# Performance work log

Measured on AMD Instinct MI355X. Metric: run time of the kernel, lower is better.

## Reference

```python
import jax
import jax.numpy as jnp
from jax import lax
import numpy as np

D_MODEL = 1024
BATCH = 2
SEQ = 8192
DEPTH = 4
DEC_BATCH = 8
DEC_SEQ = 16
PAST_LEN = 2048

CHUNK = 64
QBLOCK = 128
RMS_EPS = 1e-6
NEG_BIG = -1e30

RWKV_HEADS = 8
RWKV_HEAD_DIM = 64
RWKV_WIDTH = RWKV_HEADS * RWKV_HEAD_DIM
DECAY_LORA = 64
AAA_LORA = 64
RWKV_SHIFT_WIDTH = 3 * RWKV_WIDTH + DECAY_LORA + AAA_LORA
GN_EPS = 64e-5

MLA_HEADS = 8
MLA_NOPE = 64
MLA_ROPE = 32
MLA_V = 64
MLA_Q_LORA = 384
MLA_KV_LORA = 256
MLA_WIDTH = MLA_HEADS * MLA_V
ROPE_THETA = 10000.0

SB_HEADS = 8
SB_HEAD_DIM = 64
SB_WIDTH = SB_HEADS * SB_HEAD_DIM

N_BRANCH = 3
IN_SIZES = (RWKV_SHIFT_WIDTH, RWKV_WIDTH, MLA_Q_LORA, MLA_KV_LORA, MLA_ROPE, MLA_WIDTH,
            SB_WIDTH, SB_WIDTH, SB_WIDTH, SB_WIDTH, N_BRANCH * D_MODEL)
D_IN = (RWKV_SHIFT_WIDTH + RWKV_WIDTH + MLA_Q_LORA + MLA_KV_LORA + MLA_ROPE + MLA_WIDTH
        + 4 * SB_WIDTH + N_BRANCH * D_MODEL)
RWKV_SIZES = (RWKV_WIDTH, RWKV_WIDTH, RWKV_WIDTH, DECAY_LORA, AAA_LORA)


def _split(x, sizes):
    return jnp.split(x, np.cumsum(sizes)[:-1].tolist(), axis=-1)


def rms_norm(x, g, eps=RMS_EPS):
    xf = x.astype(jnp.float32)
    return xf * lax.rsqrt(jnp.mean(xf * xf, axis=-1, keepdims=True) + eps) * g.astype(jnp.float32)


def rope(x, pos):
    half = MLA_ROPE // 2
    inv = ROPE_THETA ** (-jnp.arange(half, dtype=jnp.float32) / half)
    ang = pos.astype(jnp.float32)[..., None] * inv
    cos, sin = jnp.cos(ang), jnp.sin(ang)
    x1, x2 = x[..., :half], x[..., half:]
    return jnp.concatenate([x1 * cos - x2 * sin, x1 * sin + x2 * cos], axis=-1)


def sweep_queries(fn, q, q_pos):
    T = q.shape[1]
    if T <= QBLOCK or T % QBLOCK:
        return fn(q, q_pos)
    nb = T // QBLOCK
    qb = jnp.moveaxis(q.reshape(q.shape[0], nb, QBLOCK, *q.shape[2:]), 1, 0)
    pb = q_pos.reshape(nb, QBLOCK)
    ob = lax.map(lambda args: fn(args[0], args[1]), (qb, pb))
    return jnp.moveaxis(ob, 0, 1).reshape(q.shape[0], T, *ob.shape[3:])


def chunk_softmax_attn(q, k, v, q_pos, k_pos):
    s = jnp.einsum('bqhd,bshd->bhqs', q, k).astype(jnp.float32) * (q.shape[-1] ** -0.5)
    mask = (k_pos // CHUNK)[None, :] <= (q_pos // CHUNK)[:, None]
    p = jax.nn.softmax(jnp.where(mask, s, NEG_BIG), axis=-1)
    return jnp.einsum('bhqs,bshd->bqhd', p, v.astype(jnp.float32))


def stick_breaking_attn(q, k, v, q_pos, k_pos):
    z = jnp.einsum('bqhd,bshd->bhqs', q, k).astype(jnp.float32) * (q.shape[-1] ** -0.5)
    mask = k_pos[None, :] < q_pos[:, None]
    log_1mb = jnp.where(mask, jax.nn.log_sigmoid(-z), 0.0)
    suffix = lax.cumsum(log_1mb, axis=3, reverse=True) - log_1mb
    a = jnp.where(mask, jnp.exp(jax.nn.log_sigmoid(z) + suffix), 0.0)
    return jnp.einsum('bhqs,bshd->bqhd', a, v.astype(jnp.float32))


def rwkv7_branch(p_shift, past_shift, S0, P, l):
    B, T, _ = p_shift.shape
    H, N = RWKV_HEADS, RWKV_HEAD_DIM
    prev = jnp.concatenate([past_shift.astype(p_shift.dtype), p_shift[:, :-1]], axis=1)
    xs = p_shift + (prev - p_shift) * P['rwkv_mu'][l]
    r, k, v, wd, ad = _split(xs, RWKV_SIZES)
    w_log = -jax.nn.softplus(-(P['rwkv_w0'][l] + jnp.tanh(wd) @ P['rwkv_w_up'][l])) - 0.5
    a = jax.nn.sigmoid(P['rwkv_a0'][l] + ad @ P['rwkv_a_up'][l])
    hd = lambda t: t.astype(jnp.float32).reshape(B, T, H, N)
    r, k, v, a = hd(r), hd(k), hd(v), hd(a)
    decay = jnp.exp(-jnp.exp(hd(w_log)))
    kk = k * P['rwkv_k_k'][l].reshape(H, N)
    kk = kk / jnp.maximum(jnp.sqrt(jnp.sum(kk * kk, axis=-1, keepdims=True)), 1e-12)
    k = k * (1.0 + (a - 1.0) * P['rwkv_k_a'][l].reshape(H, N))

    def step(S, inp):
        r_t, w_t, k_t, v_t, kk_t, a_t = inp
        sa = jnp.einsum('bhij,bhj->bhi', S, -kk_t)
        S = (S * w_t[:, :, None, :] + sa[..., :, None] * (kk_t * a_t)[..., None, :]
             + v_t[..., :, None] * k_t[..., None, :])
        return S, jnp.einsum('bhij,bhj->bhi', S, r_t)

    S_fin, ys = lax.scan(step, S0.astype(jnp.float32),
                         tuple(jnp.moveaxis(t, 1, 0) for t in (r, decay, k, v, kk, a)))
    y = jnp.moveaxis(ys, 0, 1)
    mu = jnp.mean(y, axis=-1, keepdims=True)
    var = jnp.mean(jnp.square(y - mu), axis=-1, keepdims=True)
    y = ((y - mu) * lax.rsqrt(var + GN_EPS)).reshape(B, T, RWKV_WIDTH) * P['rwkv_gn_g'][l] + P['rwkv_gn_b'][l]
    bonus = jnp.sum(r * k * P['rwkv_r_k'][l].reshape(H, N), axis=-1, keepdims=True) * v
    return y + bonus.reshape(B, T, RWKV_WIDTH), S_fin, p_shift[:, -1:]


def mla_branch(cq_raw, ckv_raw, kr_raw, past_ckv, past_kr, q_pos, k_pos, P, l):
    B, T, _ = cq_raw.shape
    q = (rms_norm(cq_raw, P['mla_q_norm'][l]) @ P['mla_w_uq'][l]).reshape(B, T, MLA_HEADS, MLA_NOPE + MLA_ROPE)
    q_nope = rms_norm(q[..., :MLA_NOPE], P['mla_qn_nope'][l])
    q_rope = rope(rms_norm(q[..., MLA_NOPE:], P['mla_qn_rope'][l]), q_pos[:, None])
    c_kv = rms_norm(ckv_raw, P['mla_kv_norm'][l])
    k_rope = rope(rms_norm(kr_raw, P['mla_kn_rope'][l]), q_pos)
    ckv_all = jnp.concatenate([past_ckv, c_kv], axis=1)
    kr_all = jnp.concatenate([past_kr, k_rope], axis=1)
    S = ckv_all.shape[1]
    kv = (ckv_all @ P['mla_w_ukv'][l]).reshape(B, S, MLA_HEADS, MLA_NOPE + MLA_V)
    k_nope = rms_norm(kv[..., :MLA_NOPE], P['mla_kn_nope'][l])
    v = kv[..., MLA_NOPE:]
    k = jnp.concatenate([k_nope, jnp.broadcast_to(kr_all[:, :, None, :].astype(jnp.float32),
                                                  (B, S, MLA_HEADS, MLA_ROPE))], axis=-1)
    qf = jnp.concatenate([q_nope, q_rope], axis=-1)
    o = sweep_queries(lambda qb, pb: chunk_softmax_attn(qb, k, v, pb, k_pos), qf, q_pos)
    return o.reshape(B, T, MLA_WIDTH), c_kv, k_rope


def sb_branch(q_raw, k_raw, v_raw, past_k, past_v, q_pos, k_pos):
    B, T, _ = q_raw.shape
    q = q_raw.reshape(B, T, SB_HEADS, SB_HEAD_DIM)
    k_new = k_raw.reshape(B, T, SB_HEADS, SB_HEAD_DIM)
    v_new = v_raw.reshape(B, T, SB_HEADS, SB_HEAD_DIM)
    k_all = jnp.concatenate([past_k, k_new], axis=1)
    v_all = jnp.concatenate([past_v, v_new], axis=1)
    o = sweep_queries(lambda qb, pb: stick_breaking_attn(qb, k_all, v_all, pb, k_pos), q, q_pos)
    return o.reshape(B, T, SB_WIDTH), k_new, v_new


def layer(x, c, q_pos, past, P, l):
    S0, shift0, ckv0, kr0, k0, v0 = past
    past_len = ckv0.shape[1]
    k_pos = jnp.concatenate([jnp.arange(past_len, dtype=jnp.int32), q_pos])
    mod = jax.nn.silu(c.astype(jnp.float32)) @ P['w_ada'][l] + P['b_ada'][l]
    shift, scale, gate = jnp.split(mod[:, None, :], 3, axis=-1)
    h = rms_norm(x, P['norm_g'][l]) * (1.0 + scale) + shift
    proj = h @ P['w_in'][l]
    pr, zA, cq, ckv, kr, zB, sq, sk, sv, zC, gates = _split(proj, IN_SIZES)
    yA, S1, shift1 = rwkv7_branch(pr, shift0, S0, P, l)
    yB, ckv1, kr1 = mla_branch(cq, ckv, kr, ckv0, kr0, q_pos, k_pos, P, l)
    yC, k1, v1 = sb_branch(sq, sk, sv, k0, v0, q_pos, k_pos)
    gA, gB, gC = jnp.split(jax.nn.sigmoid(gates), 3, axis=-1)
    merged = (gA * ((yA * jax.nn.silu(zA)) @ P['w_br_rwkv'][l])
              + gB * ((yB * jax.nn.silu(zB)) @ P['w_br_mla'][l])
              + gC * ((yC * jax.nn.silu(zC)) @ P['w_br_sb'][l]))
    x = x + gate * (merged @ P['w_out'][l])
    return x, (S1, shift1, ckv1, kr1, k1, v1)


def trunk(x, c, q_pos, pasts, P):
    new = []
    for l in range(DEPTH):
        x, st = layer(x, c, q_pos, pasts[l], P, l)
        new.append(st)
    stacked = [jnp.stack([st[i] for st in new], axis=0) for i in range(6)]
    return x, stacked


def setup_inputs(seed: int = 0) -> dict:
    key = jax.random.key(seed)
    ks = iter(jax.random.split(key, 48))
    f32 = jnp.float32

    def nrm(shape, scale=1.0):
        return jax.random.normal(next(ks), shape, f32) * scale

    def gain(shape):
        return 1.0 + nrm(shape, 0.05)

    D, L = D_MODEL, DEPTH
    return {
        'x_prompt': nrm((BATCH, SEQ, D)),
        'x_sample': nrm((DEC_BATCH, DEC_SEQ, D)),
        'state_rwkv_wkv': nrm((L, DEC_BATCH, RWKV_HEADS, RWKV_HEAD_DIM, RWKV_HEAD_DIM), 0.5),
        'state_rwkv_shift': nrm((L, DEC_BATCH, 1, RWKV_SHIFT_WIDTH)),
        'cache_mla_ckv': nrm((L, DEC_BATCH, PAST_LEN, MLA_KV_LORA)),
        'cache_mla_krope': nrm((L, DEC_BATCH, PAST_LEN, MLA_ROPE)),
        'cache_sb_k': nrm((L, DEC_BATCH, PAST_LEN, SB_HEADS, SB_HEAD_DIM)),
        'cache_sb_v': nrm((L, DEC_BATCH, PAST_LEN, SB_HEADS, SB_HEAD_DIM)),
        'c_prompt': nrm((BATCH, D)),
        'c_sample': nrm((DEC_BATCH, D)),
        'w_ada': nrm((L, D, 3 * D), 0.5 * D ** -0.5),
        'b_ada': nrm((L, 3 * D), 0.02),
        'norm_g': gain((L, D)),
        'w_in': nrm((L, D, D_IN), D ** -0.5),
        'rwkv_mu': jax.random.uniform(next(ks), (L, RWKV_SHIFT_WIDTH), f32),
        'rwkv_w0': nrm((L, RWKV_WIDTH), 0.5),
        'rwkv_w_up': nrm((L, DECAY_LORA, RWKV_WIDTH), 0.5 * DECAY_LORA ** -0.5),
        'rwkv_a0': nrm((L, RWKV_WIDTH), 0.5),
        'rwkv_a_up': nrm((L, AAA_LORA, RWKV_WIDTH), 0.5 * AAA_LORA ** -0.5),
        'rwkv_k_k': 0.85 + nrm((L, RWKV_WIDTH), 0.05),
        'rwkv_k_a': gain((L, RWKV_WIDTH)),
        'rwkv_r_k': nrm((L, RWKV_WIDTH), 0.1),
        'rwkv_gn_g': gain((L, RWKV_WIDTH)),
        'rwkv_gn_b': nrm((L, RWKV_WIDTH), 0.02),
        'w_br_rwkv': nrm((L, RWKV_WIDTH, D), RWKV_WIDTH ** -0.5),
        'mla_q_norm': gain((L, MLA_Q_LORA)),
        'mla_w_uq': nrm((L, MLA_Q_LORA, MLA_HEADS * (MLA_NOPE + MLA_ROPE)), MLA_Q_LORA ** -0.5),
        'mla_kv_norm': gain((L, MLA_KV_LORA)),
        'mla_w_ukv': nrm((L, MLA_KV_LORA, MLA_HEADS * (MLA_NOPE + MLA_V)), MLA_KV_LORA ** -0.5),
# ... rest of the reference not shown
```

## Files before the change

### kernel.hip

```cpp
#include <hip/hip_runtime.h>
#include <hip/hip_cooperative_groups.h>
#include <cstdio>
namespace cg = cooperative_groups;

#ifndef MULTI
#define MULTI 0
#endif

typedef unsigned short u16;
typedef __attribute__((ext_vector_type(8))) short bf16x8;
typedef __attribute__((ext_vector_type(16))) float f32x16;
typedef __attribute__((ext_vector_type(2))) __bf16 bf2_t;
typedef __attribute__((ext_vector_type(2))) float f2_t;
typedef __attribute__((ext_vector_type(4))) unsigned u32x4;
typedef __attribute__((ext_vector_type(2))) unsigned u32x2;
typedef __attribute__((ext_vector_type(4))) float f32x4v;
#define DI __device__ __forceinline__
#define MFMA32(a, b, c) __builtin_amdgcn_mfma_f32_32x32x16_bf16((a), (b), (c), 0, 0, 0)

constexpr int D = 1024, NL = 4, NP = 16384, NS = 128, NT = NP + NS, TP = 8192, TS = 16, PAST = 2048, SK = 2064;
constexpr int NKV = NP + 8 * SK;
constexpr int DIN = 8480;
constexpr float RMS_EPS = 1e-6f, GN_EPS = 64e-5f;
constexpr float LOG2E = 1.4426950408889634f;
// ... 538 lines not shown
    __syncthreads();
    if (TIDX() == 0) s_task4 = atomicAdd(ctr4, 1);
    __syncthreads();
    const int q4 = s_task4;
    if (q4 >= 448 + nQ + nKV) break;
    const int t0 = q4 < 896 ? ((q4 & 1) ? 448 + (q4 >> 1) : (q4 >> 1)) : q4;
    if (t0 < 448) { int bh = t0 / 28, rem = t0 - bh * 28; rwkv_pass1_task(p, bh, rem >> 2, rem & 3, smem); continue; }
    const int t = t0 - 448;
    f32x16 acc[2][2]; zero_acc(acc);
    if (t < nQ) {
      const int mt = t % 129, nt = t / 129, m0 = mt * 128;
      gemm_mainloop(acc, (const u16*)(p.ws + W_QN) + (size_t)m0 * 384, 384, (const u16*)(p.ws + W_WUQT) + ((size_t)l * 768 + nt * 128) * 384, 384, 384, smem);
      if (nt < 4) {
        const int head = nt * 2 + wn;
        float g0 = p.in[29][l * 64 + r] * QSCALE_MLA, g1 = p.in[29][l * 64 + 32 + r] * QSCALE_MLA;
#pragma unroll
        for (int bm = 0; bm < 2; bm++)
#pragma unroll
          for (int i = 0; i < 16; i++) {
            float a = acc[bm][0][i], b = acc[bm][1][i];
            float ss = red32(a * a + b * b); float rstd = rsqrtf(ss * (1.f / 64.f) + RMS_EPS);
            int row = m0 + wm * 64 + bm * 32 + crow(i, hl);
            u16* q = QF + (size_t)row * 768 + head * 96;
            q[r] = f2bf(a * rstd * g0); q[32 + r] = f2bf(b * rstd * g1);
          }
      } else {
        float g = p.in[30][l * 32 + r] * QSCALE_MLA;
#pragma unroll
        for (int bm = 0; bm < 2; bm++)
#pragma unroll
          for (int bn = 0; bn < 2; bn++)
#pragma unroll
            for (int i = 0; i < 16; i++) {
              const int head = (nt - 4) * 4 + wn * 2 + bn;
              float a = acc[bm][bn][i];
              float ss = red32(a * a); float rstd = rsqrtf(ss * (1.f / 32.f) + RMS_EPS);
              float xn = a * rstd * g; float pt = __shfl_xor(xn, 16);
              int row = m0 + wm * 64 + bm * 32 + crow(i, hl);
              const float* rp = rope + pos_of(row) * 32;
              float cs = rp[r & 15], sn = rp[16 + (r & 15)];
              float o = (r & 16) ? (pt * sn + xn * cs) : (xn * cs - pt * sn);
              QF[(size_t)row * 768 + head * 96 + 64 + r] = f2bf(o);
            }
      }
    } else {
      const int q = t - nQ, mt = q % 257, head = q / 257, m0 = mt * 128;
      gemm_mainloop(acc, (const u16*)(p.ws + W_CKVN) + (size_t)m0 * 256, 256, (const u16*)(p.ws + W_WUKVT) + ((size_t)l * 1024 + head * 128) * 256, 256, 256, smem);
      if (wn == 0) {
        float g0 = p.in[31][l * 64 + r], g1 = p.in[31][l * 64 + 32 + r];
#pragma unroll
        for (int bm = 0; bm < 2; bm++)
#pragma unroll
          for (int i = 0; i < 16; i++) {
            float a = acc[bm][0][i], b = acc[bm][1][i];
            float ss = red32(a * a + b * b); float rstd = rsqrtf(ss * (1.f / 64.f) + RMS_EPS);
            int krow = m0 + wm * 64 + bm * 32 + crow(i, hl);
            u16* k = KF + (size_t)krow * 768 + head * 96;
            k[r] = f2bf(a * rstd * g0); k[32 + r] = f2bf(b * rstd * g1);
          }
      } else {
#pragma unroll
        for (int bm = 0; bm < 2; bm++)
#pragma unroll
          for (int bn = 0; bn < 2; bn++)
#pragma unroll
            for (int g4 = 0; g4 < 4; g4++) {
              int krow = m0 + wm * 64 + bm * 32 + 8 * g4 + 4 * hl, d = bn * 32 + r;
              uint2 o; o.x = pk2(acc[bm][bn][4 * g4], acc[bm][bn][4 * g4 + 1]); o.y = pk2(acc[bm][bn][4 * g4 + 2], acc[bm][bn][4 * g4 + 3]);
              *(uint2*)(VT + vt_off(krow, head, d)) = o;
            }
      }
    }
  }
}

template <int DK, bool SB>
DI void attn_task(const u16* __restrict__ Qp, int qstride, int nq_valid, const u16* __restrict__ Kp, int kstride,
                  const u16* __restrict__ Vtp, int vstride, int nkeys, int qpos0,
                  const u16* __restrict__ Zp, u16* __restrict__ Yp, unsigned char* smem) {
  constexpr int KS = DK / 16, KSTR = DK + 8, KCH = DK / 8, NKL = 64 * KCH / 256;
  u16* sK = (u16*)smem; u16* sV = sK + 64 * KSTR;
  const int tid = TIDX(), lane = tid & 63, wave = tid >> 6, r = lane & 31, hl = lane >> 5;
  const int slot = wave * 32 + r;
  const bool wave_active = wave * 32 < nq_valid;
  const int qpos = qpos0 + slot;
  bf16x8 qf[KS];
  {
    const u16* qrow = Qp + (size_t)(slot < nq_valid ? slot : 0) * qstride + hl * 8;
#pragma unroll
    for (int ks = 0; ks < KS; ks++) qf[ks] = *(const bf16x8*)(qrow + ks * 16);
  }
  f32x16 O[2];
#pragma unroll
  for (int b = 0; b < 2; b++)
#pragma unroll
    for (int i = 0; i < 16; i++) O[b][i] = 0.f;
  float m_run = -1e30f, l_run = 0.f, R = 1.f;
  const int last_qpos = qpos0 + nq_valid - 1;
  int ntiles = SB ? (last_qpos - 1) / 64 + 1 : last_qpos / 64 + 1;
  { int mx = (nkeys + 63) >> 6; if (ntiles > mx) ntiles = mx; }
  const int wave_q0 = qpos0 + wave * 32;
  u32x4 rk[NKL], rv[2];
  auto prefetch = [&](int kt) {
#pragma unroll
    for (int i = 0; i < NKL; i++) { int c = tid + 256 * i; int row = c / KCH, ch = c - row * KCH; rk[i] = *(const u32x4*)(Kp + (size_t)(kt * 64 + row) * kstride + ch * 8); }
#pragma unroll
    for (int i = 0; i < 2; i++) { int c = tid + 256 * i; int row = c >> 3, ch = c & 7; rv[i] = *(const u32x4*)(Vtp + (size_t)row * vstride + kt * 64 + ch * 8); }
  };
  prefetch(SB ? ntiles - 1 : 0);
  for (int it = 0; it < ntiles; it++) {
    const int kt = SB ? ntiles - 1 - it : it;
    __syncthreads();
#pragma unroll
    for (int i = 0; i < NKL; i++) { int c = tid + 256 * i; int row = c / KCH, ch = c - row * KCH; *(u32x4*)(sK + row * KSTR + ch * 8) = rk[i]; }
#pragma unroll
    for (int i = 0; i < 2; i++) { int c = tid + 256 * i; int row = c >> 3, ch = c & 7; *(u32x4*)(sV + row * 72 + ch * 8) = rv[i]; }
    __syncthreads();
    { int nx = SB ? kt - 1 : kt + 1; if (it + 1 >= ntiles) nx = kt; prefetch(nx); }
    bool doit;
    if (SB) doit = wave_active && (kt * 64 < wave_q0 + 31);
    else doit = wave_active && (kt <= (wave_q0 >> 6));
    if (doit) {
    f32x16 S[2];
#pragma unroll
    for (int kb = 0; kb < 2; kb++) {
#pragma unroll
      for (int i = 0; i < 16; i++) S[kb][i] = 0.f;
#pragma unroll
      for (int ks = 0; ks < KS; ks++) {
        bf16x8 kf = *(const bf16x8*)(sK + (kb * 32 + r) * KSTR + ks * 16 + hl * 8);
        S[kb] = MFMA32(kf, qf[ks], S[kb]);
      }
    }
    const int key0 = kt * 64 + 4 * hl;
    if (!SB) {
      const bool need_mask = (kt + 1) * 64 > nkeys;
      if (need_mask) {
#pragma unroll
        for (int kb = 0; kb < 2; kb++)
#pragma unroll
          for (int i = 0; i < 16; i++) { int key = key0 + kb * 32 + (i & 3) + 8 * (i >> 2); if (key >= nkeys) S[kb][i] = -1e30f; }
      }
      float tmax = -1e30f;
#pragma unroll
      for (int kb = 0; kb < 2; kb++)
#pragma unroll
        for (int i = 0; i < 16; i++) tmax = fmaxf(tmax, S[kb][i]);
      tmax = fmaxf(tmax, __shfl_xor(tmax, 32));
      float m_new = fmaxf(m_run, tmax);
      float alpha = ex2(m_run - m_new);
      m_run = m_new;
      float ps = 0.f;
#pragma unroll
      for (int kb = 0; kb < 2; kb++)
#pragma unroll
        for (int i = 0; i < 16; i++) { float pv = ex2(S[kb][i] - m_new); S[kb][i] = pv; ps += pv; }
      l_run = l_run * alpha + ps;
#pragma unroll
      for (int b = 0; b < 2; b++)
#pragma unroll
        for (int i = 0; i < 16; i++) O[b][i] *= alpha;
    } else {
      const bool need_mask = (kt * 64 + 63 >= wave_q0) || ((kt + 1) * 64 > nkeys);
#pragma unroll
      for (int kb = 0; kb < 2; kb++)
#pragma unroll
        for (int i = 0; i < 16; i++) {
          float d = __builtin_amdgcn_rcpf(1.f + ex2(S[kb][i]));
          if (need_mask) { int key = key0 + kb * 32 + (i & 3) + 8 * (i >> 2); if (!(key < nkeys && key < qpos)) d = 1.f; }
          S[kb][i] = d;
        }
      float gs[8], pg[8], sa[8];
#pragma unroll
      for (int o = 0; o < 8; o++) { int kb = o >> 2, g = o & 3; gs[o] = (S[kb][4 * g] * S[kb][4 * g + 1]) * (S[kb][4 * g + 2] * S[kb][4 * g + 3]); }
#pragma unroll
      for (int o = 0; o < 8; o++) pg[o] = __shfl_xor(gs[o], 32);
      sa[7] = R;
#pragma unroll
      for (int o = 6; o >= 0; o--) sa[o] = sa[o + 1] * (gs[o + 1] * pg[o + 1]);
      const float total = sa[0] * (gs[0] * pg[0]);
#pragma unroll
      for (int o = 0; o < 8; o++) {
        int kb = o >> 2, g = o & 3;
        float c = hl == 0 ? sa[o] * pg[o] : sa[o];
#pragma unroll
        for (int e = 3; e >= 0; e--) {
          float d = S[kb][4 * g + e];
          S[kb][4 * g + e] = c - d * c;
          c *= d;
        }
      }
      R = total;
    }
#pragma unroll
    for (int kb = 0; kb < 2; kb++)
#pragma unroll
      for (int s2 = 0; s2 < 2; s2++) {
        uint4 u;
        u.x = pk2(S[kb][8 * s2], S[kb][8 * s2 + 1]); u.y = pk2(S[kb][8 * s2 + 2], S[kb][8 * s2 + 3]);
        u.z = pk2(S[kb][8 * s2 + 4], S[kb][8 * s2 + 5]); u.w = pk2(S[kb][8 * s2 + 6], S[kb][8 * s2 + 7]);
        bf16x8 pf = __builtin_bit_cast(bf16x8, u);
#pragma unroll
        for (int bd = 0; bd < 2; bd++) {
          const u16* vp = sV + (bd * 32 + r) * 72 + kb * 32 + s2 * 16 + hl * 4;
          uint2 lo = *(const uint2*)vp, hi = *(const uint2*)(vp + 8);
          uint4 vv; vv.x = lo.x; vv.y = lo.y; vv.z = hi.x; vv.w = hi.y;
          O[bd] = MFMA32(__builtin_bit_cast(bf16x8, vv), pf, O[bd]);
        }
      }
    }
    if (SB) {
      const bool lane_done = !wave_active || slot >= nq_valid || R < 1e-30f;
      const int wdone = __all(lane_done);
      if (__syncthreads_and(wdone)) break;
    }
  }
  if (wave_active && slot < nq_valid) {
    float sc = 1.f;
    if (!SB) { float lt = l_run + __shfl_xor(l_run, 32); sc = 1.f / lt; }
#pragma unroll
    for (int bd = 0; bd < 2; bd++)
#pragma unroll
      for (int g = 0; g < 4; g++) {
        int d0 = bd * 32 + 8 * g + 4 * hl;
        uint2 zz = *(const uint2*)(Zp + (size_t)slot * 512 + d0);
        uint2 o;
        o.x = pk2(O[bd][4 * g] * sc * bflo(zz.x), O[bd][4 * g + 1] * sc * bfhi(zz.x));
        o.y = pk2(O[bd][4 * g + 2] * sc * bflo(zz.y), O[bd][4 * g + 3] * sc * bfhi(zz.y));
        *(uint2*)(Yp + (size_t)slot * 512 + d0) = o;
      }
  }
}

template <int CTRL> DI float dpp_add(float x) {
  return x + __int_as_float(__builtin_amdgcn_update_dpp(0, __float_as_int(x), CTRL, 0xF, 0xF, true));
}
DI void allreduce16x2(float& a, float& b) {
  a = dpp_add<0xB1>(a); b = dpp_add<0xB1>(b); a = dpp_add<0x4E>(a); b = dpp_add<0x4E>(b);
  a = dpp_add<0x141>(a); b = dpp_add<0x141>(b); a = dpp_add<0x140>(a); b = dpp_add<0x140>(b);
}
#define SCAN_PREFETCH(slot, cc) { int c_ = (cc) < nch ? (cc) : nch - 1; size_t row = (size_t)(srow0 + c_ * 16 + lstep); \
    pw[slot] = *(const f32x4v*)(RWW + row * 512 + h * 64 + lpart); \
    _Pragma("unroll") for (int c = 0; c < 5; c++) px[slot][c] = *(const u32x2*)(RWX + row * 2560 + c * 512 + h * 64 + lpart); }
#define SCAN_STAGE(slot, bsel) { float* o = ops + ((bsel) * 16 + lstep) * 384 + lpart; \
    f32x4v r4 = {bflo(px[slot][0].x), bfhi(px[slot][0].x), bflo(px[slot][0].y), bfhi(px[slot][0].y)}; \
    f32x4v k4 = {bflo(px[slot][1].x), bfhi(px[slot][1].x), bflo(px[slot][1].y), bfhi(px[slot][1].y)}; \
    f32x4v v4 = {bflo(px[slot][2].x), bfhi(px[slot][2].x), bflo(px[slot][2].y), bfhi(px[slot][2].y)}; \
    f32x4v kk4 = {bflo(px[slot][3].x), bfhi(px[slot][3].x), bflo(px[slot][3].y), bfhi(px[slot][3].y)}; \
    f32x4v b4 = {bflo(px[slot][4].x), bfhi(px[slot][4].x), bflo(px[slot][4].y), bfhi(px[slot][4].y)}; \
    *(f32x4v*)(o) = pw[slot]; *(f32x4v*)(o + 64) = pw[slot] * r4; *(f32x4v*)(o + 128) = k4; *(f32x4v*)(o + 192) = v4; *(f32x4v*)(o + 256) = kk4; *(f32x4v*)(o + 320) = b4; \
    float br = b4.x * r4.x + b4.y * r4.y + b4.z * r4.z + b4.w * r4.w; \
    float kr = k4.x * r4.x + k4.y * r4.y + k4.z * r4.z + k4.w * r4.w; \
    allreduce16x2(br, kr); \
    if ((tid & 15) == 0) { sc[((bsel) * 16 + lstep) * 2] = br; sc[((bsel) * 16 + lstep) * 2 + 1] = kr; } }

DI void rwkv_pass1_task(const Params& p, int bh, int seg, int rq, unsigned char* smem) {
  float* ops = (float*)smem; float* sc = ops + 2 * 16 * 384;
  const int tid = TIDX(), i = tid >> 4, cg = tid & 15, cg4 = cg * 4;
  const int Rr = rq * 16 + i, h = bh & 7;
  const int srow0 = (bh >> 3) * TP + seg * 1024;
  const float* RWW = (const float*)(p.ws + W_RWW); const u16* RWX = (const u16*)(p.ws + W_RWX);
  float SL[4] = {0.f, 0.f, 0.f, 0.f}, SP[4];
#pragma unroll
  for (int e = 0; e < 4; e++) SP[e] = (cg4 + e == Rr) ? 1.f : 0.f;
  const int lstep = tid >> 4, lpart = (tid & 15) * 4;
  f32x4v pw[4]; u32x2 px[4][5];
  const int nch = 64;
  SCAN_PREFETCH(0, 0) SCAN_PREFETCH(1, 1) SCAN_PREFETCH(2, 2) SCAN_PREFETCH(3, 3)
  __syncthreads();
  SCAN_STAGE(0, 0)
  __syncthreads();
  __builtin_amdgcn_s_setprio(3);
  for (int cb = 0; cb < nch; cb += 4) {
#pragma unroll
    for (int k = 0; k < 4; k++) {
      const int c0 = cb + k;
      const int bsel = k & 1;
      SCAN_PREFETCH(k, c0 + 4)
#pragma unroll
      for (int st = 0; st < 16; st++) {
        const float* o = ops + (bsel * 16 + st) * 384;
        f32x4v w = *(const f32x4v*)(o + cg4), kp = *(const f32x4v*)(o + 128 + cg4);
        f32x4v kkv = *(const f32x4v*)(o + 256 + cg4), bb = *(const f32x4v*)(o + 320 + cg4);
        float v = o[192 + Rr];
        float d1 = SL[0] * kkv.x + SL[1] * kkv.y + SL[2] * kkv.z + SL[3] * kkv.w;
        float d2 = SP[0] * kkv.x + SP[1] * kkv.y + SP[2] * kkv.z + SP[3] * kkv.w;
        allreduce16x2(d1, d2);
        const float saL = -d1, saP = -d2;
        SL[0] = SL[0] * w.x + (saL * bb.x + v * kp.x); SP[0] = SP[0] * w.x + saP * bb.x;
        SL[1] = SL[1] * w.y + (saL * bb.y + v * kp.y); SP[1] = SP[1] * w.y + saP * bb.y;
        SL[2] = SL[2] * w.z + (saL * bb.z + v * kp.z); SP[2] = SP[2] * w.z + saP * bb.z;
        SL[3] = SL[3] * w.w + (saL * bb.w + v * kp.w); SP[3] = SP[3] * w.w + saP * bb.w;
      }
      SCAN_STAGE(((k + 1) & 3), (bsel ^ 1))
      __syncthreads();
    }
  }
  __builtin_amdgcn_s_setprio(0);
  const size_t so = ((size_t)(bh * 7 + seg)) * 4096 + Rr * 64 + cg4;
  *(float4*)((float*)(p.ws + W_SLOC) + so) = make_float4(SL[0], SL[1], SL[2], SL[3]);
  *(float4*)((float*)(p.ws + W_PMAT) + so) = make_float4(SP[0], SP[1], SP[2], SP[3]);
}

DI void rwkv_scan_task(const Params& p, int srow0, int T, int h, int rq, const float* S0, float* Sout, int comb_bh, int comb_seg, unsigned char* smem) {
  float* ops = (float*)smem;
  float* sc = ops + 2 * 16 * 384;
  float* ybuf = sc + 64;
  const int tid = TIDX(), i = tid >> 4, cg = tid & 15, cg4 = cg * 4;
  const int Rr = rq * 16 + i;
  const float* RWW = (const float*)(p.ws + W_RWW); const u16* RWX = (const u16*)(p.ws + W_RWX); float* YRAW = (float*)(p.ws + W_YRAW);
  float S[4];
  if (S0) { float4 s = *(const float4*)(S0 + Rr * 64 + cg4); S[0] = s.x; S[1] = s.y; S[2] = s.z; S[3] = s.w; }
  else { S[0] = S[1] = S[2] = S[3] = 0.f; }
  if (comb_bh >= 0 && comb_seg > 0) {
    const float* SLOC = (const float*)(p.ws + W_SLOC) + (size_t)comb_bh * 7 * 4096;
    const float* PMAT = (const float*)(p.ws + W_PMAT) + (size_t)comb_bh * 7 * 4096;
    float* srow = ops;
    { float4 s = *(const float4*)(SLOC + Rr * 64 + cg4); S[0] = s.x; S[1] = s.y; S[2] = s.z; S[3] = s.w; }
    for (int sp = 1; sp < comb_seg; sp++) {
      __syncthreads();
      *(float4*)(srow + i * 64 + cg4) = make_float4(S[0], S[1], S[2], S[3]);
      __syncthreads();
      float4 a = *(const float4*)(SLOC + (size_t)sp * 4096 + Rr * 64 + cg4);
      const float* P = PMAT + (size_t)sp * 4096 + cg4;
#pragma unroll 8
      for (int k = 0; k < 64; k++) {
        float sv = srow[i * 64 + k]; float4 pv = *(const float4*)(P + k * 64);
        a.x += sv * pv.x; a.y += sv * pv.y; a.z += sv * pv.z; a.w += sv * pv.w;
      }
      S[0] = a.x; S[1] = a.y; S[2] = a.z; S[3] = a.w;
    }
  }
  const int lstep = tid >> 4, lpart = (tid & 15) * 4;
  f32x4v pw[4]; u32x2 px[4][5];
  const int nch = T >> 4;
  SCAN_PREFETCH(0, 0) SCAN_PREFETCH(1, 1) SCAN_PREFETCH(2, 2) SCAN_PREFETCH(3, 3)
  __syncthreads();
  SCAN_STAGE(0, 0)
  __syncthreads();
  __builtin_amdgcn_s_setprio(3);
  for (int cb = 0; cb < nch; cb += 4) {
#pragma unroll
    for (int k = 0; k < 4; k++) {
      const int c0 = cb + k;
      if (c0 < nch) {
        const int bsel = k & 1;
        SCAN_PREFETCH(k, c0 + 4)
        float yk = 0.f;
#pragma unroll
        for (int st = 0; st < 16; st++) {
          const float* o = ops + (bsel * 16 + st) * 384;
          f32x4v w = *(const f32x4v*)(o + cg4), wr = *(const f32x4v*)(o + 64 + cg4), kp = *(const f32x4v*)(o + 128 + cg4);
          f32x4v kkv = *(const f32x4v*)(o + 256 + cg4), bb = *(const f32x4v*)(o + 320 + cg4);
          float v = o[192 + Rr];
          float br = sc[(bsel * 16 + st) * 2], kr = sc[(bsel * 16 + st) * 2 + 1];
          float d1 = S[0] * kkv.x + S[1] * kkv.y + S[2] * kkv.z + S[3] * kkv.w;
          float d2 = S[0] * wr.x + S[1] * wr.y + S[2] * wr.z + S[3] * wr.w;
          allreduce16x2(d1, d2);
          const float sa = -d1;
          S[0] = S[0] * w.x + (sa * bb.x + v * kp.x);
          S[1] = S[1] * w.y + (sa * bb.y + v * kp.y);
          S[2] = S[2] * w.z + (sa * bb.z + v * kp.z);
          S[3] = S[3] * w.w + (sa * bb.w + v * kp.w);
          float y = d2 + sa * br + v * kr;
          yk = (cg == st) ? y : yk;
        }
        ybuf[bsel * 256 + cg * 16 + i] = yk;
        SCAN_STAGE(((k + 1) & 3), (bsel ^ 1))
        __syncthreads();
        YRAW[(size_t)(srow0 + c0 * 16 + (tid >> 4)) * 512 + h * 64 + rq * 16 + (tid & 15)] = ybuf[bsel * 256 + tid];
      }
    }
  }
  __builtin_amdgcn_s_setprio(0);
  if (Sout) *(float4*)(Sout + Rr * 64 + cg4) = make_float4(S[0], S[1], S[2], S[3]);
}
constexpr int PH5_TASKS = 512 + 128 + 2048 + 256;
DI void phase5_task(const Params& p, int l, int task, unsigned char* smem) {
  const u16* Z = (const u16*)(p.ws + W_Z); u16* YG = (u16*)(p.ws + W_YG);
  if (task < 512) {
    int bh = task >> 5, seg = 7 - ((task >> 2) & 7), rq = task & 3, b = bh >> 3, h = bh & 7;
    rwkv_scan_task(p, b * TP + seg * 1024, 1024, h, rq, nullptr, seg == 7 ? p.out + O_WKV_P + ((size_t)((l * 2 + b) * 8 + h)) * 4096 : nullptr, bh, seg, smem);
    return;
  }
  task -= 448;
  if (task < 2240) {
    int which, b, h, row0, nq, qpos0, kbase, nkeys; size_t vto; int vstr;
    if (task < 192) { int j = task - 64; which = j >> 6; int bh = j & 63; b = bh >> 3; h = bh & 7; row0 = NP + b * 16; nq = 16; qpos0 = PAST; kbase = NP + b * SK; nkeys = SK; vto = VT_S_OFF + (size_t)((b * 8 + h) * 64) * SK; vstr = SK; }
    else { int j = task - 192; int qb = 63 - (j >> 5); which = (j >> 4) & 1; int bh = j & 15; b = bh >> 3; h = bh & 7; row0 = b * TP + qb * 128; nq = 128; qpos0 = qb * 128; kbase = b * TP; nkeys = TP; vto = (size_t)((b * 8 + h) * 64) * 8192; vstr = 8192; }
    if (which == 0)
      attn_task<64, true>((const u16*)(p.ws + W_SQ) + (size_t)row0 * 512 + h * 64, 512, nq, (const u16*)(p.ws + W_SBK) + (size_t)kbase * 512 + h * 64, 512,
                          (const u16*)(p.ws + W_SBVT) + vto, vstr, nkeys, qpos0, Z + ((size_t)2 * NT + row0) * 512 + h * 64, YG + ((size_t)2 * NT + row0) * 512 + h * 64, smem);
    else
      attn_task<96, false>((const u16*)(p.ws + W_QF) + (size_t)row0 * 768 + h * 96, 768, nq, (const u16*)(p.ws + W_KF) + (size_t)kbase * 768 + h * 96, 768,
                           (const u16*)(p.ws + W_MLAVT) + vto, vstr, nkeys, qpos0, Z + ((size_t)1 * NT + row0) * 512 + h * 64, YG + ((size_t)1 * NT + row0) * 512 + h * 64, smem);
    return;
  }
  {
    int j = task - 2240; int bh = j >> 2, rq = j & 3, b = bh >> 3, h = bh & 7;
    size_t so = ((size_t)((l * 8 + b) * 8 + h)) * 4096;
    rwkv_scan_task(p, NP + b * 16, 16, h, rq, p.in[2] + so, p.out + O_WKV_S + so, -1, 0, smem);
  }
}
DI void phase5(const Params& p, int l, unsigned char* smem) {
  __shared__ int s_task;
  int* ctr = (int*)(p.ws + W_CTR) + l;
  while (true) {
    __syncthreads();
    if (TIDX() == 0) s_task = atomicAdd(ctr, 1);
    __syncthreads();
    int q = s_task;
    if (q >= PH5_TASKS) break;
    int task = q < 1024 ? ((q & 1) ? 512 + (q >> 1) : (q >> 1)) : q;
    phase5_task(p, l, task, smem);
  }
}
DI void phase5b(const Params& p, int l) {
  const int lane = TIDX() & 63, wave = TIDX() >> 6;
  const float* YRAW = (const float*)(p.ws + W_YRAW); const u16* RWX = (const u16*)(p.ws + W_RWX); const float* RHO = (const float*)(p.ws + W_RHO);
  const u16* Z = (const u16*)(p.ws + W_Z); u16* YG = (u16*)(p.ws + W_YG);
  for (int task = blockIdx.x; task < NT / 4; task += gridDim.x) {
    const int row = task * 4 + wave, c0 = lane * 8;
    float y[8];
    { float4 a = *(const float4*)(YRAW + (size_t)row * 512 + c0), b = *(const float4*)(YRAW + (size_t)row * 512 + c0 + 4);
      y[0] = a.x; y[1] = a.y; y[2] = a.z; y[3] = a.w; y[4] = b.x; y[5] = b.y; y[6] = b.z; y[7] = b.w; }
    float s = 0.f;
#pragma unroll
    for (int j = 0; j < 8; j++) s += y[j];
    s += __shfl_xor(s, 1); s += __shfl_xor(s, 2); s += __shfl_xor(s, 4);
    float mu = s * (1.f / 64.f), vs = 0.f;
#pragma unroll
    for (int j = 0; j < 8; j++) { float d = y[j] - mu; vs += d * d; }
    vs += __shfl_xor(vs, 1); vs += __shfl_xor(vs, 2); vs += __shfl_xor(vs, 4);
    float rstd = rsqrtf(vs * (1.f / 64.f) + GN_EPS);
    float rho = RHO[(size_t)row * 8 + (lane >> 3)];
    uint4 vv = *(const uint4*)(RWX + (size_t)row * 2560 + 1024 + c0);
    uint4 zz = *(const uint4*)(Z + (size_t)row * 512 + c0);
    float vf[8] = {bflo(vv.x), bfhi(vv.x), bflo(vv.y), bfhi(vv.y), bflo(vv.z), bfhi(vv.z), bflo(vv.w), bfhi(vv.w)};
    float zf[8] = {bflo(zz.x), bfhi(zz.x), bflo(zz.y), bfhi(zz.y), bflo(zz.z), bfhi(zz.z), bflo(zz.w), bfhi(zz.w)};
    float o[8];
#pragma unroll
    for (int j = 0; j < 8; j++) o[j] = ((y[j] - mu) * rstd * p.in[22][l * 512 + c0 + j] + p.in[23][l * 512 + c0 + j] + rho * vf[j]) * zf[j];
    uint4 ob; ob.x = pk2(o[0], o[1]); ob.y = pk2(o[2], o[3]); ob.z = pk2(o[4], o[5]); ob.w = pk2(o[6], o[7]);
    *(uint4*)(YG + (size_t)row * 512 + c0) = ob;
  }
}

DI void wave_gemm32(f32x16& acc, const u16* A, int lda, const u16* Bt, int ldb, int K) {
  const int lane = TIDX() & 63, r = lane & 31, hl = lane >> 5;
  const u16* ap = A + (size_t)r * lda + hl * 8; const u16* bp = Bt + (size_t)r * ldb + hl * 8;
#pragma unroll 8
  for (int k = 0; k < K; k += 16) { bf16x8 a = *(const bf16x8*)(ap + k); bf16x8 b = *(const bf16x8*)(bp + k); acc = MFMA32(a, b, acc); }
}
DI void phase6(const Params& p, int l, unsigned char* smem) {
  const u16* H = (const u16*)(p.ws + W_H); const u16* WinT = (const u16*)(p.ws + W_WINT);
  const u16* YG = (const u16*)(p.ws + W_YG); u16* MG = (u16*)(p.ws + W_MG);
  for (int t0 = blockIdx.x; t0 < 32 + 128 * 8; t0 += gridDim.x) {
    if (t0 < 32) {
      const int lane = TIDX() & 63, wave = TIDX() >> 6, r = lane & 31, hl = lane >> 5;
      const int unit = t0 * 4 + wave, row0 = NP + (unit & 3) * 32, n0 = (unit >> 2) * 32;
      f32x16 mm;
#pragma unroll
      for (int i = 0; i < 16; i++) mm[i] = 0.f;
#pragma unroll 1
      for (int g = 0; g < 3; g++) {
        f32x16 ay, ag;
#pragma unroll
        for (int i = 0; i < 16; i++) { ay[i] = 0.f; ag[i] = 0.f; }
        wave_gemm32(ay, YG + ((size_t)g * NT + row0) * 512, 512, (const u16*)(p.ws + W_WBRT) + ((size_t)(l * 3 + g) * 1024 + n0) * 512, 512, 512);
        wave_gemm32(ag, H + (size_t)row0 * 1024, 1024, WinT + (size_t)(5408 + g * 1024 + n0) * 1024, 1024, 1024);
#pragma unroll
        for (int i = 0; i < 16; i++) mm[i] += sigmoidf_(ag[i]) * ay[i];
      }
#pragma unroll
      for (int i = 0; i < 16; i++) MG[(size_t)(row0 + crow(i, hl)) * 1024 + n0 + r] = f2bf(mm[i]);
      continue;
    }
    const int t = t0 - 32;
    const int bq = t & 511, mt = (bq & 7) * 16 + ((bq >> 3) & 15), nt = (t >> 9) * 4 + (bq >> 7), m0 = mt * 128, n0 = nt * 128;

    unsigned mpk[2][2][8];
#pragma unroll
    for (int a = 0; a < 2; a++)
#pragma unroll
      for (int b = 0; b < 2; b++)
#pragma unroll
        for (int j = 0; j < 8; j++) mpk[a][b][j] = 0u;
#pragma unroll 1
    for (int g = 0; g < 3; g++) {
      f32x16 acc[2][2]; zero_acc(acc);
      gemm_mainloop(acc, YG + ((size_t)g * NT + m0) * 512, 512, (const u16*)(p.ws + W_WBRT) + ((size_t)(l * 3 + g) * 1024 + n0) * 512, 512, 512, smem);
      unsigned ypk[2][2][8];
#pragma unroll
      for (int a = 0; a < 2; a++)
#pragma unroll
        for (int b = 0; b < 2; b++)
#pragma unroll
          for (int j = 0; j < 8; j++) ypk[a][b][j] = pk2(acc[a][b][2 * j], acc[a][b][2 * j + 1]);
      zero_acc(acc);
      gemm_mainloop(acc, H + (size_t)m0 * 1024, 1024, WinT + (size_t)(5408 + g * 1024 + n0) * 1024, 1024, 1024, smem);
#pragma unroll
      for (int a = 0; a < 2; a++)
#pragma unroll
        for (int b = 0; b < 2; b++)
#pragma unroll
          for (int j = 0; j < 8; j++) {
            float lo = bflo(mpk[a][b][j]) + sigmoidf_(acc[a][b][2 * j]) * bflo(ypk[a][b][j]);
            float hi = bfhi(mpk[a][b][j]) + sigmoidf_(acc[a][b][2 * j + 1]) * bfhi(ypk[a][b][j]);
            mpk[a][b][j] = pk2(lo, hi);
          }
    }
    {
      const int lane = TIDX() & 63, wave = TIDX() >> 6, wm = wave >> 1, wn = wave & 1, r = lane & 31, hl = lane >> 5;
#pragma unroll
      for (int a = 0; a < 2; a++)
#pragma unroll
        for (int b = 0; b < 2; b++)
#pragma unroll
          for (int j = 0; j < 8; j++) {
            int col = n0 + wn * 64 + b * 32 + r;
            int row0 = m0 + wm * 64 + a * 32;
            MG[(size_t)(row0 + crow(2 * j, hl)) * 1024 + col] = (u16)(mpk[a][b][j] & 0xffffu);
            MG[(size_t)(row0 + crow(2 * j + 1, hl)) * 1024 + col] = (u16)(mpk[a][b][j] >> 16);
          }
    }
  }
}
DI void phase7(const Params& p, int l, unsigned char* smem) {
  const u16* MG = (const u16*)(p.ws + W_MG);
  const float* mod = (const float*)(p.ws + W_MOD);
  const int ntile = 32 + 128 * 8, nextra = (l + 1 < NL) ? WIN_TT + SMALLW_TT : 0;
  for (int t0 = blockIdx.x; t0 < ntile + nextra; t0 += gridDim.x) {
    if (t0 >= ntile + WIN_TT) { smallw_transpose_task(p, l + 1, t0 - ntile - WIN_TT, smem); continue; }
    if (t0 >= ntile) { win_transpose_task(p, l + 1, t0 - ntile, smem); continue; }
    if (t0 < 32) {
      const int lane = TIDX() & 63, wave = TIDX() >> 6, r = lane & 31, hl = lane >> 5;
      const int unit = t0 * 4 + wave, row0 = NP + (unit & 3) * 32, n0 = (unit >> 2) * 32;
      f32x16 a;
#pragma unroll
      for (int i = 0; i < 16; i++) a[i] = 0.f;
      wave_gemm32(a, MG + (size_t)row0 * 1024, 1024, (const u16*)(p.ws + W_WOUTT) + ((size_t)l * 1024 + n0) * 1024, 1024, 1024);
#pragma unroll
      for (int i = 0; i < 16; i++) {
        const int row = row0 + crow(i, hl), col = n0 + r;
        float xo = xrow_ptr(p, l, row)[col];
        float gt = mod[(l * 10 + bidx_of(row)) * 3072 + 2048 + col];
        p.out[(size_t)row * D + col] = xo + gt * a[i];
      }
      continue;
    }
    const int t = t0 - 32;
    const int bq = t & 511, mt = (bq & 7) * 16 + ((bq >> 3) & 15), nt = (t >> 9) * 4 + (bq >> 7), m0 = mt * 128, n0 = nt * 128;

    f32x16 acc[2][2]; zero_acc(acc);
    gemm_mainloop(acc, MG + (size_t)m0 * 1024, 1024, (const u16*)(p.ws + W_WOUTT) + ((size_t)l * 1024 + n0) * 1024, 1024, 1024, smem);
    foreach_acc(acc, m0, n0, [&](int row, int col, float v) {
      float xo = xrow_ptr(p, l, row)[col];
      float gt = mod[(l * 10 + bidx_of(row)) * 3072 + 2048 + col];
      p.out[(size_t)row * D + col] = xo + gt * v;
    });
  }
}

#define XB_TMO      128
#define XB_XCNT(j)  (256  + 64 * (j))
#define XB_XSUB(j)  (1280 + 64 * (j))
#define XB_XGEN(j)  (2304 + 64 * (j))
#define XB_TOP      3328
#define XB_TOPGEN   3392
#define XB_SPIN_CAP (1u << 18)
DI unsigned xb_ld(unsigned* q) { return __hip_atomic_load(q, __ATOMIC_RELAXED, __HIP_MEMORY_SCOPE_AGENT); }
DI unsigned xb_add(unsigned* q, unsigned v) { return __hip_atomic_fetch_add(q, v, __ATOMIC_RELAXED, __HIP_MEMORY_SCOPE_AGENT); }
DI unsigned xb_xcc_id() { return (unsigned)__builtin_amdgcn_s_getreg((3 << 11) | 20) & 0xFu; }
#define XB_SPIN(cond, bar) do { unsigned _sp = 0; while (cond) { __builtin_amdgcn_s_sleep(1); \
    if ((++_sp & 255u) == 0u) { if (xb_ld(&(bar)[XB_TMO])) break; if (_sp > XB_SPIN_CAP) { atomicAdd(&(bar)[XB_TMO], 1u); break; } } } } while (0)
DI void xbar(const Params& p, unsigned* xbst) {
  asm volatile("s_waitcnt vmcnt(0)" ::: "memory");
  __syncthreads();
  if (TIDX() == 0) {
    unsigned* bar = (unsigned*)(p.ws + W_XBAR);
    const unsigned x = xb_xcc_id();
    __builtin_amdgcn_s_waitcnt(0);
    const unsigned nloc = xbst[0], nx = xbst[1];
    const unsigned old = xb_add(&bar[XB_XSUB(x)], 1u);
    const unsigned gen = old / nloc;
    if (old + 1u == (gen + 1u) * nloc) {
      __builtin_amdgcn_fence(__ATOMIC_RELEASE, "agent");
      asm volatile("s_waitcnt vmcnt(0)" ::: "memory");
      const unsigned og = xb_add(&bar[XB_TOP], 1u);
      const unsigned tg = og / nx;
      if (og + 1u == (tg + 1u) * nx) xb_add(&bar[XB_TOPGEN], 1u);
      else XB_SPIN(xb_ld(&bar[XB_TOPGEN]) == tg, bar);
      __builtin_amdgcn_fence(__ATOMIC_ACQUIRE, "agent");
      xb_add(&bar[XB_XGEN(x)], 1u);
      asm volatile("s_waitcnt vmcnt(0)" ::: "memory");
    } else {
      XB_SPIN(xb_ld(&bar[XB_XGEN(x)]) == gen, bar);
      __builtin_amdgcn_fence(__ATOMIC_ACQUIRE, "agent");
      asm volatile("s_waitcnt vmcnt(0)" ::: "memory");
    }
  }
  __syncthreads();
}
DI int opq(int v) { asm volatile("" : "+s"(v)); return v; }
#if MULTI
template <int PH> __global__ void __launch_bounds__(256, 2) phase_kernel(Params p, int l) {
  __shared__ __attribute__((aligned(16))) unsigned char smem[SMEM_BYTES];
  if (PH == 0) phase0(p, smem);
  if (PH == 1) phase1(p, l);
  if (PH == 2) phase2(p, l, smem);
  if (PH == 3) phase3(p, l);
  if (PH == 4) phase4(p, l, smem);
  if (PH == 5) phase5(p, l, smem);
  if (PH == 6) phase5b(p, l);
  if (PH == 7) phase6(p, l, smem);
  if (PH == 8) phase7(p, l, smem);
}
#else
__global__ void __launch_bounds__(256, 2) mega_kernel(Params p_arg) {
  __shared__ __attribute__((aligned(16))) unsigned char smem[SMEM_BYTES];
  const Params& p = *(const Params*)__builtin_amdgcn_kernarg_segment_ptr();
  cg::grid_group grid = cg::this_grid();
  __shared__ unsigned xbst[4];
  if (TIDX() == 0) (void)xb_add((unsigned*)(p.ws + W_XBAR) + XB_XCNT(xb_xcc_id()), 1u);
  phase0(p, smem);
  grid.sync();
  if (TIDX() == 0) {
    unsigned* bar = (unsigned*)(p.ws + W_XBAR);
    const unsigned x = xb_xcc_id();
    unsigned cnt = 0u, mine = 0u;
    for (unsigned j = 0; j < 16; ++j) { const unsigned c = xb_ld(&bar[XB_XCNT(j)]); cnt += (c > 0u) ? 1u : 0u; mine = (j == x) ? c : mine; }
    xbst[0] = mine > 0u ? mine : 1u; xbst[1] = cnt > 0u ? cnt : 1u;
  }
  for (int l = 0; l < NL; l++) {
    phase1(p, opq(l)); xbar(p, xbst);
    phase2(p, opq(l), smem); xbar(p, xbst);
    phase3(p, opq(l)); xbar(p, xbst);
    phase4(p, opq(l), smem); xbar(p, xbst);
    phase5(p, opq(l), smem); xbar(p, xbst);
    phase5b(p, opq(l)); xbar(p, xbst);
    phase6(p, opq(l), smem); xbar(p, xbst);
    phase7(p, opq(l), smem); xbar(p, xbst);
  }
}
#endif

extern "C" void kernel_launch(void* const* d_in, const int* in_sizes, int n_in, void* d_out, int out_size, void* d_ws, size_t ws_size, hipStream_t stream) {
  Params p{};
  for (int i = 0; i < 36; i++) p.in[i] = (const float*)d_in[i];
  p.out = (float*)d_out;
  p.ws = (unsigned char*)d_ws;
  if (ws_size < W_TOTAL) fprintf(stderr, "workspace too small: %zu < %zu\n", ws_size, (size_t)W_TOTAL);
  hipMemsetAsync((unsigned char*)d_ws + W_CTR, 0, 256 + 3456 * 4, stream);
#if MULTI
  const int G = 1024;
  phase_kernel<0><<<G, 256, 0, stream>>>(p, 0);
  for (int l = 0; l < NL; l++) {
    phase_kernel<1><<<G, 256, 0, stream>>>(p, l);
    phase_kernel<2><<<G, 256, 0, stream>>>(p, l);
    phase_kernel<3><<<G, 256, 0, stream>>>(p, l);
    phase_kernel<4><<<G, 256, 0, stream>>>(p, l);
    phase_kernel<5><<<G, 256, 0, stream>>>(p, l);
    phase_kernel<6><<<G, 256, 0, stream>>>(p, l);
    phase_kernel<7><<<G, 256, 0, stream>>>(p, l);
    phase_kernel<8><<<G, 256, 0, stream>>>(p, l);
  }
#else
  static int grid_blocks = 0;
  if (!grid_blocks) {
    int dev = 0, cus = 0, per_cu = 0;
    hipGetDevice(&dev);
    hipDeviceGetAttribute(&cus, hipDeviceAttributeMultiprocessorCount, dev);
    hipOccupancyMaxActiveBlocksPerMultiprocessor(&per_cu, mega_kernel, 256, 0);
    if (per_cu > 2) per_cu = 2;
    grid_blocks = cus * per_cu;
  }
  void* args[] = {&p};
  hipError_t e = hipLaunchCooperativeKernel((void*)mega_kernel, dim3(grid_blocks), dim3(256), args, 0, stream);
// ... 4 lines not shown
```

Before: 8.017 ms.

## Process two state row-groups per RWKV scan task, halving scan tasks

Each RWKV scan task now handles two 16-row quarters of the 64x64 state instead of one, and odd row-quarter tasks return immediately. This reuses the staged per-step operands (w, kkv, bb, kp) and the DPP reductions across twice the state rows, and frees half the workgroups for other tasks. The prefetch ring shrinks from 4 to 2 stages to fit the doubled per-thread state. The trade-off is half the parallelism on the serial scan's critical path and longer per-task latency.

Measured after the change: 7.875 ms. Within noise of the previous version (-1.8%).

```diff
diff --git a/kernel.hip b/kernel.hip
--- a/kernel.hip
+++ b/kernel.hip
@@ -864,39 +864,54 @@
   *(float4*)((float*)(p.ws + W_PMAT) + so) = make_float4(SP[0], SP[1], SP[2], SP[3]);
 }
 
+DI void allreduce16x4(float& a, float& b, float& c, float& d) {
+  a = dpp_add<0xB1>(a); b = dpp_add<0xB1>(b); c = dpp_add<0xB1>(c); d = dpp_add<0xB1>(d);
+  a = dpp_add<0x4E>(a); b = dpp_add<0x4E>(b); c = dpp_add<0x4E>(c); d = dpp_add<0x4E>(d);
+  a = dpp_add<0x141>(a); b = dpp_add<0x141>(b); c = dpp_add<0x141>(c); d = dpp_add<0x141>(d);
+  a = dpp_add<0x140>(a); b = dpp_add<0x140>(b); c = dpp_add<0x140>(c); d = dpp_add<0x140>(d);
+}
 DI void rwkv_scan_task(const Params& p, int srow0, int T, int h, int rq, const float* S0, float* Sout, int comb_bh, int comb_seg, unsigned char* smem) {
+  if (rq & 1) return;
   float* ops = (float*)smem;
   float* sc = ops + 2 * 16 * 384;
   float* ybuf = sc + 64;
   const int tid = TIDX(), i = tid >> 4, cg = tid & 15, cg4 = cg * 4;
-  const int Rr = rq * 16 + i;
   const float* RWW = (const float*)(p.ws + W_RWW); const u16* RWX = (const u16*)(p.ws + W_RWX); float* YRAW = (float*)(p.ws + W_YRAW);
-  float S[4];
-  if (S0) { float4 s = *(const float4*)(S0 + Rr * 64 + cg4); S[0] = s.x; S[1] = s.y; S[2] = s.z; S[3] = s.w; }
-  else { S[0] = S[1] = S[2] = S[3] = 0.f; }
+  float S[2][4];
+#pragma unroll
+  for (int g = 0; g < 2; g++) {
+    const int Rr = (rq + g) * 16 + i;
+    if (S0) { float4 s = *(const float4*)(S0 + Rr * 64 + cg4); S[g][0] = s.x; S[g][1] = s.y; S[g][2] = s.z; S[g][3] = s.w; }
+    else { S[g][0] = S[g][1] = S[g][2] = S[g][3] = 0.f; }
+  }
   if (comb_bh >= 0 && comb_seg > 0) {
     const float* SLOC = (const float*)(p.ws + W_SLOC) + (size_t)comb_bh * 7 * 4096;
     const float* PMAT = (const float*)(p.ws + W_PMAT) + (size_t)comb_bh * 7 * 4096;
     float* srow = ops;
-    { float4 s = *(const float4*)(SLOC + Rr * 64 + cg4); S[0] = s.x; S[1] = s.y; S[2] = s.z; S[3] = s.w; }
+#pragma unroll
+    for (int g = 0; g < 2; g++) { float4 s = *(const float4*)(SLOC + ((rq + g) * 16 + i) * 64 + cg4); S[g][0] = s.x; S[g][1] = s.y; S[g][2] = s.z; S[g][3] = s.w; }
     for (int sp = 1; sp < comb_seg; sp++) {
       __syncthreads();
-      *(float4*)(srow + i * 64 + cg4) = make_float4(S[0], S[1], S[2], S[3]);
+#pragma unroll
+      for (int g = 0; g < 2; g++) *(float4*)(srow + (g * 16 + i) * 64 + cg4) = make_float4(S[g][0], S[g][1], S[g][2], S[g][3]);
       __syncthreads();
-      float4 a = *(const float4*)(SLOC + (size_t)sp * 4096 + Rr * 64 + cg4);
+      float4 a0 = *(const float4*)(SLOC + (size_t)sp * 4096 + (rq * 16 + i) * 64 + cg4);
+      float4 a1 = *(const float4*)(SLOC + (size_t)sp * 4096 + (rq * 16 + 16 + i) * 64 + cg4);
       const float* P = PMAT + (size_t)sp * 4096 + cg4;
 #pragma unroll 8
       for (int k = 0; k < 64; k++) {
-        float sv = srow[i * 64 + k]; float4 pv = *(const float4*)(P + k * 64);
-        a.x += sv * pv.x; a.y += sv * pv.y; a.z += sv * pv.z; a.w += sv * pv.w;
-      }
-      S[0] = a.x; S[1] = a.y; S[2] = a.z; S[3] = a.w;
+        float s0 = srow[i * 64 + k], s1 = srow[(16 + i) * 64 + k]; float4 pv = *(const float4*)(P + k * 64);
+        a0.x += s0 * pv.x; a0.y += s0 * pv.y; a0.z += s0 * pv.z; a0.w += s0 * pv.w;
+        a1.x += s1 * pv.x; a1.y += s1 * pv.y; a1.z += s1 * pv.z; a1.w += s1 * pv.w;
+      }
+      S[0][0] = a0.x; S[0][1] = a0.y; S[0][2] = a0.z; S[0][3] = a0.w;
+      S[1][0] = a1.x; S[1][1] = a1.y; S[1][2] = a1.z; S[1][3] = a1.w;
     }
   }
   const int lstep = tid >> 4, lpart = (tid & 15) * 4;
-  f32x4v pw[4]; u32x2 px[4][5];
+  f32x4v pw[2]; u32x2 px[2][5];
   const int nch = T >> 4;
-  SCAN_PREFETCH(0, 0) SCAN_PREFETCH(1, 1) SCAN_PREFETCH(2, 2) SCAN_PREFETCH(3, 3)
+  SCAN_PREFETCH(0, 0) SCAN_PREFETCH(1, 1)
   __syncthreads();
   SCAN_STAGE(0, 0)
   __syncthreads();
@@ -907,35 +922,42 @@
       const int c0 = cb + k;
       if (c0 < nch) {
         const int bsel = k & 1;
-        SCAN_PREFETCH(k, c0 + 4)
-        float yk = 0.f;
-#pragma unroll
+        SCAN_PREFETCH((k & 1), c0 + 2)
+        float yk0 = 0.f, yk1 = 0.f;
+#pragma unroll 8
         for (int st = 0; st < 16; st++) {
           const float* o = ops + (bsel * 16 + st) * 384;
           f32x4v w = *(const f32x4v*)(o + cg4), wr = *(const f32x4v*)(o + 64 + cg4), kp = *(const f32x4v*)(o + 128 + cg4);
           f32x4v kkv = *(const f32x4v*)(o + 256 + cg4), bb = *(const f32x4v*)(o + 320 + cg4);
-          float v = o[192 + Rr];
+          float v0 = o[192 + rq * 16 + i], v1 = o[192 + rq * 16 + 16 + i];
           float br = sc[(bsel * 16 + st) * 2], kr = sc[(bsel * 16 + st) * 2 + 1];
-          float d1 = S[0] * kkv.x + S[1] * kkv.y + S[2] * kkv.z + S[3] * kkv.w;
-          float d2 = S[0] * wr.x + S[1] * wr.y + S[2] * wr.z + S[3] * wr.w;
-          allreduce16x2(d1, d2);
-          const float sa = -d1;
-          S[0] = S[0] * w.x + (sa * bb.x + v * kp.x);
-          S[1] = S[1] * w.y + (sa * bb.y + v * kp.y);
-          S[2] = S[2] * w.z + (sa * bb.z + v * kp.z);
-          S[3] = S[3] * w.w + (sa * bb.w + v * kp.w);
-          float y = d2 + sa * br + v * kr;
-          yk = (cg == st) ? y : yk;
+          float da0 = S[0][0] * kkv.x + S[0][1] * kkv.y + S[0][2] * kkv.z + S[0][3] * kkv.w;
+          float dy0 = S[0][0] * wr.x + S[0][1] * wr.y + S[0][2] * wr.z + S[0][3] * wr.w;
+          float da1 = S[1][0] * kkv.x + S[1][1] * kkv.y + S[1][2] * kkv.z + S[1][3] * kkv.w;
+          float dy1 = S[1][0] * wr.x + S[1][1] * wr.y + S[1][2] * wr.z + S[1][3] * wr.w;
+          allreduce16x4(da0, dy0, da1, dy1);
+          S[0][0] = S[0][0] * w.x + (v0 * kp.x - da0 * bb.x); S[1][0] = S[1][0] * w.x + (v1 * kp.x - da1 * bb.x);
+          S[0][1] = S[0][1] * w.y + (v0 * kp.y - da0 * bb.y); S[1][1] = S[1][1] * w.y + (v1 * kp.y - da1 * bb.y);
+          S[0][2] = S[0][2] * w.z + (v0 * kp.z - da0 * bb.z); S[1][2] = S[1][2] * w.z + (v1 * kp.z - da1 * bb.z);
+          S[0][3] = S[0][3] * w.w + (v0 * kp.w - da0 * bb.w); S[1][3] = S[1][3] * w.w + (v1 * kp.w - da1 * bb.w);
+          float y0 = dy0 - da0 * br + v0 * kr, y1 = dy1 - da1 * br + v1 * kr;
+          yk0 = (cg == st) ? y0 : yk0; yk1 = (cg == st) ? y1 : yk1;
         }
-        ybuf[bsel * 256 + cg * 16 + i] = yk;
-        SCAN_STAGE(((k + 1) & 3), (bsel ^ 1))
+        ybuf[bsel * 512 + cg * 16 + i] = yk0; ybuf[bsel * 512 + 256 + cg * 16 + i] = yk1;
+        SCAN_STAGE(((k + 1) & 1), (bsel ^ 1))
         __syncthreads();
-        YRAW[(size_t)(srow0 + c0 * 16 + (tid >> 4)) * 512 + h * 64 + rq * 16 + (tid & 15)] = ybuf[bsel * 256 + tid];
+        {
+          float* yo = YRAW + (size_t)(srow0 + c0 * 16 + (tid >> 4)) * 512 + h * 64 + rq * 16 + (tid & 15);
+          yo[0] = ybuf[bsel * 512 + tid]; yo[16] = ybuf[bsel * 512 + 256 + tid];
+        }
       }
     }
   }
   __builtin_amdgcn_s_setprio(0);
-  if (Sout) *(float4*)(Sout + Rr * 64 + cg4) = make_float4(S[0], S[1], S[2], S[3]);
+  if (Sout) {
+#pragma unroll
+    for (int g = 0; g < 2; g++) *(float4*)(Sout + ((rq + g) * 16 + i) * 64 + cg4) = make_float4(S[g][0], S[g][1], S[g][2], S[g][3]);
+  }
 }
 constexpr int PH5_TASKS = 512 + 128 + 2048 + 256;
 DI void phase5_task(const Params& p, int l, int task, unsigned char* smem) {
```
